# Kernel optimization log

Hardware: AMD Instinct MI355X
Metric: run time of the kernel (lower is better)

The kernel has to match this reference:

```python
import math
import jax
import jax.numpy as jnp
from jax import lax

D_MODEL = 1024
BATCH = 32
SEQ = 256
DEPTH = 4
DEC_BATCH = 8
DEC_SEQ = 2048
PAST_LEN = 256

GRID_W = 64
H_A = 4
HEAD_DIM_A = 128
A_WIDTH = H_A * HEAD_DIM_A
SHORT_CONV = 5
CHUNK = 64
S5_GROUP = 16
S5_STATE = 64
B_WIDTH = 512
S5_GROUPS = B_WIDTH // S5_GROUP
H_C = 8
QK_NOPE = 64
QK_ROPE = 32
V_HEAD = 64
Q_LORA = 384
KV_LORA = 256
C_WIDTH = H_C * V_HEAD
ROPE_BASE = 10000.0
Q_BLOCK = 128
N_BRANCH = 3
BRANCH_WIDTH = 512
D_FF = 2816
FFN_CONV = 3
NORM_EPS = 1e-6
IN_SPLITS = (3 * A_WIDTH, A_WIDTH, 2 * H_A, 2 * H_A, B_WIDTH, Q_LORA, KV_LORA, QK_ROPE, N_BRANCH * D_MODEL)
IN_WIDTH = 4 * A_WIDTH + 4 * H_A + B_WIDTH + Q_LORA + KV_LORA + QK_ROPE + N_BRANCH * D_MODEL


def rmsnorm(x, gain):
    xf = x.astype(jnp.float32)
    y = xf * lax.rsqrt(jnp.mean(xf * xf, axis=-1, keepdims=True) + NORM_EPS)
    return y * gain.astype(jnp.float32)


def l2norm(x):
    return x * lax.rsqrt(jnp.sum(x * x, axis=-1, keepdims=True) + NORM_EPS)


def dwconv_centred(x, w):
    width = w.shape[0]
    pad = width // 2
    length = x.shape[1]
    xp = jnp.pad(x, ((0, 0), (pad, pad), (0, 0)))
    return sum(xp[:, i:i + length] * w[i] for i in range(width))


def split_columns(t, widths):
    parts, start = [], 0
    for wd in widths:
        parts.append(t[..., start:start + wd])
        start += wd
    return parts


def modulation(cvec, w_mod, b_mod):
    m = jax.nn.silu(cvec.astype(jnp.float32)) @ w_mod.astype(jnp.float32) + b_mod.astype(jnp.float32)
    return [t[:, None, :] for t in jnp.split(m, 6, axis=-1)]


def axial_rope(length):
    rows = length // GRID_W
    row = jnp.repeat(jnp.arange(rows, dtype=jnp.float32), GRID_W)
    col = (jnp.arange(length) % GRID_W).astype(jnp.float32)
    n_freq = QK_ROPE // 4
    inv_freq = 1.0 / (ROPE_BASE ** (jnp.arange(n_freq, dtype=jnp.float32) / n_freq))
    ang = jnp.concatenate([row[:, None] * inv_freq, col[:, None] * inv_freq], axis=-1)
    return jnp.cos(ang), jnp.sin(ang)


def apply_rope(x, cos, sin):
    half = x.shape[-1] // 2
    x1, x2 = x[..., :half], x[..., half:]
    return jnp.concatenate([x1 * cos - x2 * sin, x2 * cos + x1 * sin], axis=-1)


def chunk_gated_delta(q, k, v, g, beta, s0):
    bsz, length, nh, dk = q.shape
    dv = v.shape[-1]
    n = length // CHUNK

    def chunks(t):
        return t.reshape(bsz, n, CHUNK, nh, t.shape[-1]).transpose(1, 0, 3, 2, 4)

    qc, kc, vc = chunks(q * dk ** -0.5), chunks(k), chunks(v)
    gc = jnp.cumsum(chunks(g[..., None])[..., 0], axis=-1)
    bc = chunks(beta[..., None])
    lower = jnp.tril(jnp.ones((CHUNK, CHUNK), dtype=bool))
    diff = gc[..., :, None] - gc[..., None, :]
    decay = jnp.where(lower, jnp.exp(jnp.where(lower, diff, 0.0)), 0.0)
    kb = kc * bc
    a_strict = jnp.einsum('nbhcd,nbhed->nbhce', kb, kc) * decay
    rhs = jnp.concatenate([vc * bc, kb * jnp.exp(gc)[..., None]], axis=-1)
    sol = lax.linalg.triangular_solve(a_strict, rhs, left_side=True, lower=True, unit_diagonal=True)
    u, w = sol[..., :dv], sol[..., dv:]
    qk = jnp.einsum('nbhcd,nbhed->nbhce', qc, kc) * decay

    def step(state, inp):
        q_i, k_i, u_i, w_i, g_i, qk_i = inp
        v_new = u_i - jnp.einsum('bhcd,bhdv->bhcv', w_i, state)
        o_i = (jnp.einsum('bhcd,bhdv->bhcv', q_i * jnp.exp(g_i)[..., None], state)
               + jnp.einsum('bhce,bhev->bhcv', qk_i, v_new))
        g_last = g_i[..., -1:]
        state = (state * jnp.exp(g_last)[..., None]
                 + jnp.einsum('bhcd,bhcv->bhdv', k_i * jnp.exp(g_last - g_i)[..., None], v_new))
        return state, o_i

    s_final, o = lax.scan(step, s0, (qc, kc, u, w, gc, qk))
    o = o.transpose(1, 0, 3, 2, 4).reshape(bsz, length, nh, dv)
    return o, s_final


def gated_deltanet(qkv, z, beta_logit, alpha_logit, conv_w, a_log, dt_bias, g_out, s0):
    f32 = jnp.float32
    bsz, length, _ = qkv.shape
    qkv = jax.nn.silu(dwconv_centred(qkv.astype(f32), conv_w.astype(f32)))
    q, k, v = jnp.split(qkv, 3, axis=-1)

    def heads(t):
        return t.reshape(bsz, length, H_A, HEAD_DIM_A)

    q, k, v = l2norm(heads(q)), l2norm(heads(k)), heads(v)
    beta = jax.nn.sigmoid(beta_logit.astype(f32))
    g = -jnp.exp(a_log.astype(f32)) * jax.nn.softplus(alpha_logit.astype(f32) + dt_bias.astype(f32))

    def flip(t):
        return jnp.flip(t, axis=1)

    o_f, s_f = chunk_gated_delta(q, k, v, g[:, :, 0], beta[:, :, 0], s0[:, 0])
    o_b, s_b = chunk_gated_delta(flip(q), flip(k), flip(v), flip(g[:, :, 1]), flip(beta[:, :, 1]), s0[:, 1])
    o = rmsnorm(o_f + flip(o_b), g_out) * jax.nn.silu(heads(z.astype(f32)))
    return o.reshape(bsz, length, A_WIDTH), jnp.stack([s_f, s_b], axis=1)


def s5_diag_scan(u, lam_bar, b_bar, h0):
    bu = jnp.einsum('blgc,gpc->blgp', u.astype(jnp.complex64), b_bar)
    bu = bu.at[:, 0].add(lam_bar * h0)
    a = jnp.broadcast_to(lam_bar, bu.shape)

    def combine(e1, e2):
        a1, b1 = e1
        a2, b2 = e2
        return a1 * a2, a2 * b1 + b2

    _, h = lax.associative_scan(combine, (a, bu), axis=1)
    return h


def s5_mixer(u, lam_re, lam_im, log_dt, b_re, b_im, c_re, c_im, d_skip, w_glu, b_glu, h0):
    f32 = jnp.float32
    bsz, length, _ = u.shape
    uf = u.astype(f32).reshape(bsz, length, S5_GROUPS, S5_GROUP)
    lam = lax.complex(lam_re.astype(f32), lam_im.astype(f32))
    lam_bar = jnp.exp(lam * jnp.exp(log_dt.astype(f32))[..., None])
    b_bar = ((lam_bar - 1.0) / lam)[..., None] * lax.complex(b_re.astype(f32), b_im.astype(f32))

    def flip(t):
        return jnp.flip(t, axis=1)

    h_f = s5_diag_scan(uf, lam_bar[0], b_bar[0], h0[:, 0])
    h_b = flip(s5_diag_scan(flip(uf), lam_bar[1], b_bar[1], h0[:, 1]))
    c_mat = lax.complex(c_re.astype(f32), c_im.astype(f32))
    y = (jnp.real(jnp.einsum('blgp,gcp->blgc', h_f + h_b, c_mat))
         + d_skip.astype(f32).reshape(S5_GROUPS, S5_GROUP) * uf)
    y = jax.nn.gelu(y.reshape(bsz, length, B_WIDTH))
    y = y * jax.nn.sigmoid(y @ w_glu.astype(f32) + b_glu.astype(f32))
    final = jnp.stack([h_f[:, -1], h_b[:, 0]], axis=1)
    return y, final


def mla_keys(ckv, k_rope, w_kv_b):
    bsz, length, _ = ckv.shape
    kv = (ckv @ w_kv_b).reshape(bsz, length, H_C, QK_NOPE + V_HEAD)
    k_nope, v = kv[..., :QK_NOPE], kv[..., QK_NOPE:]
    k_r = jnp.broadcast_to(k_rope[:, :, None, :], (bsz, length, H_C, QK_ROPE))
    return jnp.concatenate([k_nope, k_r], axis=-1), v


def blocked_attention(q, k, v):
    bsz, lq, nh, dqk = q.shape
    nb = lq // Q_BLOCK
    qb = q.reshape(bsz, nb, Q_BLOCK, nh, dqk).transpose(1, 0, 2, 3, 4)
    scale = dqk ** -0.5

    def one_block(q_blk):
        s = jnp.einsum('bqhd,bkhd->bhqk', q_blk, k) * scale
        p = jax.nn.softmax(s, axis=-1)
        return jnp.einsum('bhqk,bkhv->bqhv', p, v)

    o = lax.map(one_block, qb)
    return o.transpose(1, 0, 2, 3, 4).reshape(bsz, lq, nh, v.shape[-1])


def mla_mixer(qa, kva, krope, g_q_a, w_q_b, g_kv_a, w_kv_b, cache):
    f32 = jnp.float32
    bsz, length, _ = qa.shape
    q = (rmsnorm(qa, g_q_a) @ w_q_b.astype(f32)).reshape(bsz, length, H_C, QK_NOPE + QK_ROPE)
    ckv = rmsnorm(kva, g_kv_a)
    krope = krope.astype(f32)
    w_kv_b = w_kv_b.astype(f32)
    if cache is None:
        k, v = mla_keys(ckv, krope, w_kv_b)
    else:
        cache_ckv, cache_krope = cache
        cos, sin = axial_rope(length)
        q = jnp.concatenate([q[..., :QK_NOPE], apply_rope(q[..., QK_NOPE:], cos[:, None], sin[:, None])], axis=-1)
        k_lat, v_lat = mla_keys(ckv, apply_rope(krope, cos, sin), w_kv_b)
        k_ctx, v_ctx = mla_keys(cache_ckv.astype(f32), cache_krope.astype(f32), w_kv_b)
        k = jnp.concatenate([k_ctx, k_lat], axis=1)
        v = jnp.concatenate([v_ctx, v_lat], axis=1)
    o = blocked_attention(q, k, v)
    return o.reshape(bsz, length, C_WIDTH), ckv, krope


def token_mixers(h, lp, ctx):
    f32 = jnp.float32
    bsz, length, _ = h.shape
    proj = h @ lp['w_in'].astype(f32)
    a_qkv, a_z, a_beta, a_alpha, b_u, c_qa, c_kva, c_kr, gate_logit = split_columns(proj, IN_SPLITS)
    if ctx is None:
        s0 = jnp.zeros((bsz, 2, H_A, HEAD_DIM_A, HEAD_DIM_A), f32)
        h0 = jnp.zeros((bsz, 2, S5_GROUPS, S5_STATE), jnp.complex64)
        mla_cache = None
    else:
        st_delta, st_re, st_im, c_ckv, c_krope = ctx
        s0 = st_delta.astype(f32)
        h0 = lax.complex(st_re.astype(f32), st_im.astype(f32))
        mla_cache = (c_ckv, c_krope)
    o_a, s_delta = gated_deltanet(a_qkv, a_z, a_beta.reshape(bsz, length, 2, H_A),
                                  a_alpha.reshape(bsz, length, 2, H_A), lp['conv_qkv'], lp['a_log'],
                                  lp['dt_bias'], lp['g_delta_out'], s0)
    o_b, s_s5 = s5_mixer(b_u, lp['s5_lam_re'], lp['s5_lam_im'], lp['s5_log_dt'], lp['s5_b_re'], lp['s5_b_im'],
                         lp['s5_c_re'], lp['s5_c_im'], lp['s5_d'], lp['w_glu'], lp['b_glu'], h0)
    o_c, ckv, krope = mla_mixer(c_qa, c_kva, c_kr, lp['g_q_a'], lp['w_q_b'], lp['g_kv_a'], lp['w_kv_b'], mla_cache)
    branches = jnp.stack([o_a, o_b, o_c], axis=2)
    per_branch = jnp.einsum('blnw,nwd->blnd', branches, lp['w_branch'].astype(f32))
    gates = jax.nn.sigmoid(gate_logit.astype(f32)).reshape(bsz, length, N_BRANCH, D_MODEL)
    out = jnp.sum(gates * per_branch, axis=2) @ lp['w_out'].astype(f32)
    if ctx is None:
        return out, (s_delta, jnp.real(s_s5), jnp.imag(s_s5), ckv, krope)
    return out, None


def conv_mlp(h, w_up, conv_w, conv_b, w_down):
# ... rest of the reference not shown
```

## Files before the change

### kernel.hip

```cpp
#include <hip/hip_runtime.h>
#include <hip/hip_cooperative_groups.h>
#include <cstdio>
namespace cg = cooperative_groups;

#define DI __device__ __forceinline__
typedef __bf16 bf16;
using bf16x8 = __attribute__((ext_vector_type(8))) short;
using f32x4 = __attribute__((ext_vector_type(4))) float;
using f32x16 = __attribute__((ext_vector_type(16))) float;
typedef unsigned short u16;

constexpr int T_ = 24576, TP_ = 8192;
constexpr int NCH = 384;
constexpr long long O_SD = 25165824LL, O_S5RE = 41943040LL, O_S5IM = 42467328LL, O_CKV = 42991616LL, O_KR = 51380224LL;

constexpr size_t W_IN = 0;
constexpr size_t W_G = W_IN + 3328ull * 1024;
constexpr size_t W_QB = W_G + 3072ull * 1024;
constexpr size_t W_KVB = W_QB + 768ull * 384;
constexpr size_t W_GLU = W_KVB + 1024ull * 256;
constexpr size_t W_BR = W_GLU + 512ull * 512;
constexpr size_t W_OUT = W_BR + 1024ull * 1536;
constexpr size_t W_UP = W_OUT + 1024ull * 1024;
constexpr size_t W_DN = W_UP + 5632ull * 1024;
constexpr size_t W_LAYER = W_DN + 1024ull * 2816;

constexpr size_t al(size_t x) { return (x + 255) & ~(size_t)255; }
constexpr size_t B_W = 0;
constexpr size_t B_MODS = al(B_W + 4 * W_LAYER * 2);
constexpr size_t B_ROPE = al(B_MODS + 4ull * 9 * 6144 * 4);
constexpr size_t B_LAMB = al(B_ROPE + 2048ull * 32 * 4);
constexpr size_t B_LAM64 = al(B_LAMB + 4ull * 2 * 32 * 64 * 8);
constexpr size_t B_BBT = al(B_LAM64 + 4ull * 2 * 32 * 64 * 8);
constexpr size_t B_CMT = al(B_BBT + 4ull * 2 * 32 * 128 * 16 * 2);
constexpr size_t B_CKVC = al(B_CMT + 4ull * 32 * 16 * 128 * 2);
constexpr size_t B_H = al(B_CKVC + 4ull * 2048 * 256 * 2);
constexpr size_t B_QKV = al(B_H + (size_t)T_ * 1024 * 2);
constexpr size_t B_Z = al(B_QKV + (size_t)T_ * 1536 * 2);
constexpr size_t B_US5 = al(B_Z + (size_t)T_ * 512 * 2);
constexpr size_t B_QA = al(B_US5 + (size_t)T_ * 512 * 2);
constexpr size_t B_KVA = al(B_QA + (size_t)T_ * 384 * 2);
constexpr size_t B_MISC = al(B_KVA + (size_t)T_ * 256 * 2);
constexpr size_t B_QN = al(B_MISC + (size_t)T_ * 48 * 4);
constexpr size_t B_KN = al(B_QN + (size_t)T_ * 512 * 2);
constexpr size_t B_VV = al(B_KN + (size_t)T_ * 512 * 2);
constexpr size_t B_KT = al(B_VV + (size_t)T_ * 512 * 2);
constexpr size_t B_BG = al(B_KT + (size_t)T_ * 512 * 2);
constexpr size_t B_TM = al(B_BG + (size_t)T_ * 16 * 4);
constexpr size_t B_QKM = al(B_TM + (size_t)T_ * 512 * 2);
constexpr size_t B_GC = al(B_QKM + (size_t)T_ * 512 * 2);
constexpr size_t B_BC = al(B_GC + (size_t)NCH * 4 * 2 * 64 * 4);
constexpr size_t KB_P = 32ull * 8 * 256 * 96, KB_S = 8ull * 8 * 2304 * 96;
constexpr size_t VT_P = 32ull * 8 * 64 * 256, VT_S = 8ull * 8 * 64 * 2304;
constexpr size_t B_KB = al(B_BC + (size_t)NCH * 4 * 2 * 64 * 4);
constexpr size_t B_VT = al(B_KB + (KB_P + KB_S) * 2);
constexpr size_t B_QM = al(B_VT + (VT_P + VT_S) * 2);
constexpr size_t B_HEND = al(B_QM + (size_t)T_ * 768 * 2);
constexpr size_t B_HIN = al(B_HEND + (size_t)NCH * 32 * 2 * 64 * 8);
constexpr size_t B_Y5 = al(B_HIN + (size_t)NCH * 32 * 2 * 64 * 8);
constexpr size_t B_OC = al(B_Y5 + (size_t)T_ * 512 * 2);
constexpr size_t B_END = al(B_OC + (size_t)T_ * 512 * 2);
constexpr size_t B_OF = B_QKV;
constexpr size_t B_OB = B_QKV + (size_t)T_ * 512 * 2;
constexpr size_t B_MG = B_QKV;
constexpr size_t B_OA = B_QN;
constexpr size_t B_OB5 = B_KN;
constexpr size_t B_UP = B_QKV;
constexpr size_t B_ACT = B_KB;
static_assert(B_UP + (size_t)T_ * 5632 * 2 <= B_KB, "UP overlaps ACT");
static_assert(B_ACT + (size_t)T_ * 2816 * 2 <= B_END, "ACT too big");
constexpr size_t B_BAR = B_END;
constexpr size_t B_TOTAL = B_BAR + 256;
static_assert(B_TOTAL <= 768ull * 1024 * 1024, "workspace too big");

struct Params {
  const float* in[39];
  float* out;
  char* ws;
  unsigned* bar;
};

DI int otid() { int t = (int)__builtin_amdgcn_workitem_id_x(); asm volatile("" : "+v"(t)); return t; }
DI unsigned pack2(float a, float b) {
  typedef __attribute__((ext_vector_type(2))) __bf16 bf2;
  bf2 v; v[0] = (__bf16)a; v[1] = (__bf16)b;
  return __builtin_bit_cast(unsigned, v);
}
DI u16 f2bf(float a) { return (u16)(pack2(a, 0.f) & 0xffffu); }
DI float bf2f(u16 u) { return __uint_as_float(((unsigned)u) << 16); }
DI float blo(unsigned u) { return __uint_as_float(u << 16); }
DI float bhi(unsigned u) { return __uint_as_float(u & 0xffff0000u); }
DI float wave_sum(float v) {
#pragma unroll
  for (int o = 32; o > 0; o >>= 1) v += __shfl_xor(v, o);
  return v;
}
DI float sigmoidf_(float x) { return 1.f / (1.f + __expf(-x)); }
DI float siluf_(float x) { return x / (1.f + __expf(-x)); }
DI int tok_v(int t) { return t < TP_ ? 0 : 1 + ((t - TP_) >> 11); }
DI int crow(int r, int h2) { return (r & 3) + 8 * (r >> 2) + 4 * h2; }
DI bf16x8 mk8(unsigned a, unsigned b, unsigned c, unsigned d) {
  uint4 p = make_uint4(a, b, c, d);
  return __builtin_bit_cast(bf16x8, p);
}
DI bf16x8 pack_acc(const f32x16& x, int s) {
  return mk8(pack2(x[8 * s], x[8 * s + 1]), pack2(x[8 * s + 2], x[8 * s + 3]), pack2(x[8 * s + 4], x[8 * s + 5]),
             pack2(x[8 * s + 6], x[8 * s + 7]));
}
DI bf16x8 load_perm(const u16* rowptr, int s, int h2) {
  uint2 a = *(const uint2*)(rowptr + 16 * s + 4 * h2);
  uint2 b = *(const uint2*)(rowptr + 16 * s + 8 + 4 * h2);
  return mk8(a.x, a.y, b.x, b.y);
}
DI unsigned swap16(unsigned u) { return (u >> 16) | (u << 16); }
DI bf16x8 load_perm_rev(const u16* rowptr, int base, int s, int h2) {
  uint2 a = *(const uint2*)(rowptr + 60 - base - 16 * s - 4 * h2);
  uint2 b = *(const uint2*)(rowptr + 52 - base - 16 * s - 4 * h2);
  return mk8(swap16(a.y), swap16(a.x), swap16(b.y), swap16(b.x));
}
#define MFMA16(a, b, c) __builtin_amdgcn_mfma_f32_16x16x32_bf16((a), (b), (c), 0, 0, 0)
#define MFMA32(a, b, c) __builtin_amdgcn_mfma_f32_32x32x16_bf16((a), (b), (c), 0, 0, 0)

template <int NJ, bool SWAP = true>
DI void gemm_core(f32x4 (&acc)[4][NJ], const u16* __restrict__ A, int lda, const u16* __restrict__ B, int ldb, int K,
                  u16* sm) {
  const int tid = otid(), lane = tid & 63, w = tid >> 6, wr = w >> 1, wc = w & 1;
  const int fr = lane & 15, fq = lane >> 4;
  constexpr int RS = 136;
  const int lrow = tid >> 4, lkc = tid & 15;
  uint4 a0, a1, a2, a3, a4, a5, a6, a7, b0, b1, b2, b3, b4, b5, b6, b7;
  b4 = b5 = b6 = b7 = make_uint4(0, 0, 0, 0);
  const u16* ap = A + (size_t)lrow * lda + lkc * 8;
  const u16* bp = B + (size_t)lrow * ldb + lkc * 8;
  const int nk = K >> 7;
  u16* as = sm;
  u16* bs = sm + 128 * RS;
  {
    const int k0 = 0;
    a0 = *(const uint4*)(ap + (size_t)(0 * 16) * lda + k0);
    a1 = *(const uint4*)(ap + (size_t)(1 * 16) * lda + k0);
    a2 = *(const uint4*)(ap + (size_t)(2 * 16) * lda + k0);
    a3 = *(const uint4*)(ap + (size_t)(3 * 16) * lda + k0);
    a4 = *(const uint4*)(ap + (size_t)(4 * 16) * lda + k0);
    a5 = *(const uint4*)(ap + (size_t)(5 * 16) * lda + k0);
    a6 = *(const uint4*)(ap + (size_t)(6 * 16) * lda + k0);
    a7 = *(const uint4*)(ap + (size_t)(7 * 16) * lda + k0);
    b0 = *(const uint4*)(bp + (size_t)(0 * 16) * ldb + k0);
    b1 = *(const uint4*)(bp + (size_t)(1 * 16) * ldb + k0);
    b2 = *(const uint4*)(bp + (size_t)(2 * 16) * ldb + k0);
    b3 = *(const uint4*)(bp + (size_t)(3 * 16) * ldb + k0);
    if (NJ == 4) b4 = *(const uint4*)(bp + (size_t)(4 * 16) * ldb + k0);
    if (NJ == 4) b5 = *(const uint4*)(bp + (size_t)(5 * 16) * ldb + k0);
    if (NJ == 4) b6 = *(const uint4*)(bp + (size_t)(6 * 16) * ldb + k0);
    if (NJ == 4) b7 = *(const uint4*)(bp + (size_t)(7 * 16) * ldb + k0);
  }
  for (int kt = 0; kt < nk; ++kt) {
    __syncthreads();
    *(uint4*)(as + (lrow + 0 * 16) * RS + lkc * 8) = a0;
    *(uint4*)(as + (lrow + 1 * 16) * RS + lkc * 8) = a1;
    *(uint4*)(as + (lrow + 2 * 16) * RS + lkc * 8) = a2;
    *(uint4*)(as + (lrow + 3 * 16) * RS + lkc * 8) = a3;
    *(uint4*)(as + (lrow + 4 * 16) * RS + lkc * 8) = a4;
    *(uint4*)(as + (lrow + 5 * 16) * RS + lkc * 8) = a5;
    *(uint4*)(as + (lrow + 6 * 16) * RS + lkc * 8) = a6;
    *(uint4*)(as + (lrow + 7 * 16) * RS + lkc * 8) = a7;
    *(uint4*)(bs + (lrow + 0 * 16) * RS + lkc * 8) = b0;
    *(uint4*)(bs + (lrow + 1 * 16) * RS + lkc * 8) = b1;
    *(uint4*)(bs + (lrow + 2 * 16) * RS + lkc * 8) = b2;
    *(uint4*)(bs + (lrow + 3 * 16) * RS + lkc * 8) = b3;
    if (NJ == 4) *(uint4*)(bs + (lrow + 4 * 16) * RS + lkc * 8) = b4;
    if (NJ == 4) *(uint4*)(bs + (lrow + 5 * 16) * RS + lkc * 8) = b5;
    if (NJ == 4) *(uint4*)(bs + (lrow + 6 * 16) * RS + lkc * 8) = b6;
    if (NJ == 4) *(uint4*)(bs + (lrow + 7 * 16) * RS + lkc * 8) = b7;
    __syncthreads();
    {
      const int k0 = (kt + 1 < nk ? kt + 1 : kt) * 128;
    a0 = *(const uint4*)(ap + (size_t)(0 * 16) * lda + k0);
    a1 = *(const uint4*)(ap + (size_t)(1 * 16) * lda + k0);
    a2 = *(const uint4*)(ap + (size_t)(2 * 16) * lda + k0);
    a3 = *(const uint4*)(ap + (size_t)(3 * 16) * lda + k0);
    a4 = *(const uint4*)(ap + (size_t)(4 * 16) * lda + k0);
    a5 = *(const uint4*)(ap + (size_t)(5 * 16) * lda + k0);
    a6 = *(const uint4*)(ap + (size_t)(6 * 16) * lda + k0);
    a7 = *(const uint4*)(ap + (size_t)(7 * 16) * lda + k0);
    b0 = *(const uint4*)(bp + (size_t)(0 * 16) * ldb + k0);
    b1 = *(const uint4*)(bp + (size_t)(1 * 16) * ldb + k0);
    b2 = *(const uint4*)(bp + (size_t)(2 * 16) * ldb + k0);
    b3 = *(const uint4*)(bp + (size_t)(3 * 16) * ldb + k0);
    if (NJ == 4) b4 = *(const uint4*)(bp + (size_t)(4 * 16) * ldb + k0);
    if (NJ == 4) b5 = *(const uint4*)(bp + (size_t)(5 * 16) * ldb + k0);
    if (NJ == 4) b6 = *(const uint4*)(bp + (size_t)(6 * 16) * ldb + k0);
    if (NJ == 4) b7 = *(const uint4*)(bp + (size_t)(7 * 16) * ldb + k0);
    }
    __builtin_amdgcn_s_setprio(1);
#pragma unroll
    for (int ks = 0; ks < 4; ++ks) {
      bf16x8 af[4], bfr[NJ];
#pragma unroll
      for (int i = 0; i < 4; ++i) af[i] = *(const bf16x8*)(as + (wr * 64 + i * 16 + fr) * RS + ks * 32 + fq * 8);
#pragma unroll
      for (int j = 0; j < NJ; ++j) bfr[j] = *(const bf16x8*)(bs + (wc * NJ * 16 + j * 16 + fr) * RS + ks * 32 + fq * 8);
#pragma unroll
      for (int i = 0; i < 4; ++i)
#pragma unroll
        for (int j = 0; j < NJ; ++j) acc[i][j] = SWAP ? MFMA16(bfr[j], af[i], acc[i][j]) : MFMA16(af[i], bfr[j], acc[i][j]);
    }
    __builtin_amdgcn_s_setprio(0);
  }
}
template <int NJ>
DI void zero_acc(f32x4 (&acc)[4][NJ]) {
#pragma unroll
  for (int i = 0; i < 4; ++i)
#pragma unroll
    for (int j = 0; j < NJ; ++j) acc[i][j] = f32x4{0.f, 0.f, 0.f, 0.f};
}
#define EPI_LOOP(NJ_)                                                              \
  const int e_lane = otid() & 63, e_w = otid() >> 6;                               \
  const int e_wr = e_w >> 1, e_wc = e_w & 1, e_fr = e_lane & 15, e_fq = e_lane >> 4; \
  _Pragma("unroll") for (int i = 0; i < 4; ++i)                                    \
  _Pragma("unroll") for (int j = 0; j < NJ_; ++j)
#define EROW (e_wr * 64 + i * 16 + e_fr)
#define ECOL4(NJ_) (e_wc * NJ_ * 16 + j * 16 + e_fq * 4)
DI uint2 pack4(const f32x4& v) { return make_uint2(pack2(v[0], v[1]), pack2(v[2], v[3])); }

// ... 698 lines not shown
        const float4 g4 = *(const float4*)(gcl + 32 * mi + 8 * a + 4 * h2);
        Vn[mi][4 * a + 0] *= __expf(glast - g4.x); Vn[mi][4 * a + 1] *= __expf(glast - g4.y);
        Vn[mi][4 * a + 2] *= __expf(glast - g4.z); Vn[mi][4 * a + 3] *= __expf(glast - g4.w);
      }
      Vsb[mi][0] = pack_acc(Vn[mi], 0); Vsb[mi][1] = pack_acc(Vn[mi], 1);
    }
    const float eg = __expf(glast);
#pragma unroll
    for (int t = 0; t < 4; ++t) {
#pragma unroll
      for (int r = 0; r < 16; ++r) S[t][r] *= eg;
      const u16* ktrow = KTs + (32 * t + n) * 72;
#pragma unroll
      for (int mi = 0; mi < 2; ++mi)
#pragma unroll
        for (int s = 0; s < 2; ++s) {
          bf16x8 a = dir ? load_perm_rev(ktrow, 32 * mi, s, h2) : load_perm(ktrow + 32 * mi, s, h2);
          S[t] = MFMA32(a, Vsb[mi][s], S[t]);
        }
      SCHED_FENCE();
    }
  }
  if (seq < 32) {
    float* so = p.out + O_SD + ((size_t)((seq * 4 + l) * 2 + dir) * 4 + h) * 16384;
#pragma unroll
    for (int t = 0; t < 4; ++t)
#pragma unroll
      for (int r = 0; r < 16; ++r) so[(size_t)(32 * t + crow(r, h2)) * 128 + dvc] = S[t][r];
  }
}

DI void attn_tile(const Params& p, int seq, int head, int qb, u16* sm) {
  const int lane = otid() & 63, w = otid() >> 6;
  const int n = lane & 31, h2 = lane >> 5;
  int tq0, nkeys; size_t kbo, vto;
  if (seq < 32) { tq0 = seq * 256 + qb * 128 + w * 32; nkeys = 256; kbo = (size_t)(seq * 8 + head) * 256 * 96; vto = (size_t)(seq * 8 + head) * 64 * 256; }
  else { const int s = seq - 32; tq0 = TP_ + s * 2048 + qb * 128 + w * 32; nkeys = 2304; kbo = KB_P + (size_t)(s * 8 + head) * 2304 * 96; vto = VT_P + (size_t)(s * 8 + head) * 64 * 2304; }
  const u16* kb = (const u16*)(p.ws + B_KB) + kbo;
  const u16* vt = (const u16*)(p.ws + B_VT) + vto;
  const u16* qm = (const u16*)(p.ws + B_QM) + (size_t)(tq0 + n) * 768 + head * 96;
  bf16x8 qf[6];
#pragma unroll
  for (int ks = 0; ks < 6; ++ks) qf[ks] = *(const bf16x8*)(qm + ks * 16 + h2 * 8);
  f32x16 O[2];
#pragma unroll
  for (int r = 0; r < 16; ++r) { O[0][r] = 0.f; O[1][r] = 0.f; }
  float mrun = -1e30f, lsum = 0.f;
  const int nkt = nkeys >> 6;
  constexpr int KST = 104, VST = 72, STG = 64 * KST + 64 * VST;
  const int tid_ = otid();
  uint4 rk0, rk1, rk2, rv0, rv1;
  const int kc0 = tid_, kc1 = tid_ + 256, kc2 = tid_ + 512;
  const u16* kg0 = kb + (size_t)(kc0 / 12) * 96 + (kc0 % 12) * 8;
  const u16* kg1 = kb + (size_t)(kc1 / 12) * 96 + (kc1 % 12) * 8;
  const u16* kg2 = kb + (size_t)(kc2 / 12) * 96 + (kc2 % 12) * 8;
  const u16* vg0 = vt + (size_t)(tid_ >> 3) * nkeys + (tid_ & 7) * 8;
  const u16* vg1 = vt + (size_t)((tid_ + 256) >> 3) * nkeys + (tid_ & 7) * 8;
  const int kl0 = (kc0 / 12) * KST + (kc0 % 12) * 8, kl1 = (kc1 / 12) * KST + (kc1 % 12) * 8, kl2 = (kc2 / 12) * KST + (kc2 % 12) * 8;
  const int vl0 = (tid_ >> 3) * VST + (tid_ & 7) * 8, vl1 = ((tid_ + 256) >> 3) * VST + (tid_ & 7) * 8;
#define AT_GLOAD(kt_) do { rk0 = *(const uint4*)(kg0 + (size_t)(kt_) * 6144); rk1 = *(const uint4*)(kg1 + (size_t)(kt_) * 6144); \
    rk2 = *(const uint4*)(kg2 + (size_t)(kt_) * 6144); rv0 = *(const uint4*)(vg0 + (kt_) * 64); rv1 = *(const uint4*)(vg1 + (kt_) * 64); } while (0)
#define AT_SSTORE(st_) do { u16* ks2_ = sm + (st_) * STG; u16* vs2_ = ks2_ + 64 * KST; \
    *(uint4*)(ks2_ + kl0) = rk0; *(uint4*)(ks2_ + kl1) = rk1; *(uint4*)(ks2_ + kl2) = rk2; *(uint4*)(vs2_ + vl0) = rv0; *(uint4*)(vs2_ + vl1) = rv1; } while (0)
  __syncthreads();
  AT_GLOAD(0); AT_SSTORE(0);
  __syncthreads();
  for (int kt = 0; kt < nkt; ++kt) {
    const bool more = kt + 1 < nkt;
    if (more) AT_GLOAD(kt + 1);
    const u16* ks_ = sm + (kt & 1) * STG;
    const u16* vs_ = ks_ + 64 * KST;
    f32x16 St[2];
#pragma unroll
    for (int sub = 0; sub < 2; ++sub) {
#pragma unroll
      for (int r = 0; r < 16; ++r) St[sub][r] = 0.f;
      const u16* kr = ks_ + (sub * 32 + n) * KST + h2 * 8;
#pragma unroll
      for (int ks = 0; ks < 6; ++ks) St[sub] = MFMA32(*(const bf16x8*)(kr + ks * 16), qf[ks], St[sub]);
    }
    float mx = St[0][0];
#pragma unroll
    for (int r = 0; r < 16; ++r) { mx = fmaxf(mx, St[0][r]); mx = fmaxf(mx, St[1][r]); }
    mx = fmaxf(mx, __shfl_xor(mx, 32));
    const float mnew = fmaxf(mrun, mx);
    const float alpha = exp2f(mrun - mnew);
    mrun = mnew;
    float ps = 0.f;
#pragma unroll
    for (int sub = 0; sub < 2; ++sub)
#pragma unroll
      for (int r = 0; r < 16; ++r) { float e = exp2f(St[sub][r] - mnew); St[sub][r] = e; ps += e; }
    lsum = lsum * alpha + ps;
#pragma unroll
    for (int r = 0; r < 16; ++r) { O[0][r] *= alpha; O[1][r] *= alpha; }
#pragma unroll
    for (int sub = 0; sub < 2; ++sub)
#pragma unroll
      for (int s = 0; s < 2; ++s) {
        const bf16x8 pb = pack_acc(St[sub], s);
#pragma unroll
        for (int dt = 0; dt < 2; ++dt)
          O[dt] = MFMA32(load_perm(vs_ + (dt * 32 + n) * VST + sub * 32, s, h2), pb, O[dt]);
      }
    if (more) AT_SSTORE((kt + 1) & 1);
    __syncthreads();
  }
  lsum += __shfl_xor(lsum, 32);
  const float inv = 1.f / lsum;
  u16* oc = (u16*)(p.ws + B_OC) + (size_t)(tq0 + n) * 512 + head * 64;
#pragma unroll
  for (int dt = 0; dt < 2; ++dt)
#pragma unroll
    for (int a = 0; a < 4; ++a) {
      const int dv = dt * 32 + 8 * a + 4 * h2;
      *(uint2*)(oc + dv) = make_uint2(pack2(O[dt][4 * a] * inv, O[dt][4 * a + 1] * inv), pack2(O[dt][4 * a + 2] * inv, O[dt][4 * a + 3] * inv));
    }
}

DI void delta_out_tile(const Params& p, int l, int tile) {
  const int lane = otid() & 63, w = otid() >> 6;
  const u16* of = (const u16*)(p.ws + B_OF);
  const u16* ob = (const u16*)(p.ws + B_OB);
  const u16* z = (const u16*)(p.ws + B_Z);
  u16* oa = (u16*)(p.ws + B_OA);
  const float g0 = p.in[17][l * 128 + 2 * lane], g1 = p.in[17][l * 128 + 2 * lane + 1];
#pragma unroll 1
  for (int q = 0; q < 16; ++q) {
    const size_t t = (size_t)tile * 16 + w * 4 + (q >> 2);
    const int hh = q & 3;
    const size_t off = t * 512 + hh * 128 + 2 * lane;
    unsigned a = *(const unsigned*)(of + off), b = *(const unsigned*)(ob + off), zz = *(const unsigned*)(z + off);
    float o0 = blo(a) + blo(b), o1 = bhi(a) + bhi(b);
    float ss = wave_sum(o0 * o0 + o1 * o1);
    float rstd = rsqrtf(ss * (1.f / 128.f) + 1e-6f);
    float y0 = o0 * rstd * g0 * siluf_(blo(zz)), y1 = o1 * rstd * g1 * siluf_(bhi(zz));
    *(unsigned*)(oa + off) = pack2(y0, y1);
  }
}

DI void grid_barrier(unsigned* bar, unsigned target) {
  asm volatile("s_waitcnt vmcnt(0) lgkmcnt(0)" ::: "memory");
  __syncthreads();
  if (otid() == 0) {
    __builtin_amdgcn_fence(__ATOMIC_RELEASE, "agent");
    asm volatile("s_waitcnt vmcnt(0)" ::: "memory");
    __hip_atomic_fetch_add(bar, 1u, __ATOMIC_RELAXED, __HIP_MEMORY_SCOPE_AGENT);
    while (__hip_atomic_load(bar, __ATOMIC_RELAXED, __HIP_MEMORY_SCOPE_AGENT) < target) __builtin_amdgcn_s_sleep(5);
    __builtin_amdgcn_fence(__ATOMIC_ACQUIRE, "agent");
    asm volatile("s_waitcnt vmcnt(0)" ::: "memory");
  }
  __syncthreads();
}
#define GSYNC() do { bar_target += gridDim.x; grid_barrier(p.bar, bar_target); } while (0)
#ifndef ONLY
#define PH(n) 1
#else
#define PH(n) ((n) == ONLY || (n) / 100 == ONLY || (n) == ONLY / 100)
#endif
__global__ void __launch_bounds__(256, 2) mega(Params p) {
  cg::grid_group grid = cg::this_grid();
  __shared__ __attribute__((aligned(16))) char smem_raw[73728];
  u16* sm = (u16*)smem_raw;
  float* smf = (float*)smem_raw;
  const int nb = gridDim.x, bid = blockIdx.x;
  unsigned bar_target = 0;
  grid.sync();

  if (PH(0)) {
    const int tid = otid();
    for (int j = bid; j < 4 * CJ8; j += nb) conv_job(p, j / CJ8, j % CJ8, smf);
    for (int j = bid; j < 4 * 96; j += nb) mods_tile(p, j / 96, j % 96, smf);
    for (int j = bid; j < 64; j += nb) s5pre_tile(p, j);
    {
      const float4* xp = (const float4*)p.in[0];
      const float4* xs = (const float4*)p.in[1];
      float4* o = (float4*)p.out;
      const size_t nP = (size_t)TP_ * 256, nT = (size_t)T_ * 256;
      for (size_t i = (size_t)bid * 256 + tid; i < nT; i += (size_t)nb * 256) o[i] = i < nP ? xp[i] : xs[i - nP];
    }
    {
      float* rope = (float*)(p.ws + B_ROPE);
      for (int i = bid * 256 + tid; i < 2048 * 16; i += nb * 256) {
        const int pos = i >> 4, f = i & 15;
        const float invf = 1.f / powf(10000.f, (float)(f & 7) * 0.125f);
        const float ang = (f < 8 ? (float)(pos >> 6) : (float)(pos & 63)) * invf;
        float sn, cs;
        sincosf(ang, &sn, &cs);
        rope[i * 2] = cs; rope[i * 2 + 1] = sn;
      }
    }
    {
      u16* cc = (u16*)(p.ws + B_CKVC);
      for (int i = bid * 256 + tid; i < 8 * 4 * 256 * 256 / 2; i += nb * 256) {
        const int e = i * 2;
        const int c = e & 255, pos = (e >> 8) & 255, l = (e >> 16) & 3, b = e >> 18;
        float2 v = *(const float2*)(p.in[5] + e);
        *(unsigned*)(cc + ((size_t)(l * 2048 + b * 256 + pos)) * 256 + c) = pack2(v.x, v.y);
      }
    }
  }
  GSYNC();

  for (int l = 0; l < 4; ++l) {
    const u16* WL = (const u16*)(p.ws + B_W) + (size_t)l * W_LAYER;
    const float* mods = (const float*)(p.ws + B_MODS);
    if (PH(1)) norm_phase(p, l, 0, 1, p.in[11] + l * 1024);
    GSYNC();
    if (PH(2)) gemm_in_phase(p, l, sm);
    GSYNC();
    if (PH(3)) {
      for (int j = bid; j < NCH; j += nb) delta_prep_tile(p, l, j, sm);
      for (int j = bid; j < T_ / 4; j += nb) mla_prep_tile(p, l, j);
      for (int j = bid; j < 256; j += nb) cache_rope_tile(p, l, j);
      for (int j = bid; j < NCH * 16; j += nb) s5_chunk_tile(p, l, j >> 4, j & 15, 0, sm);
    }
    GSYNC();
    if (PH(4)) {
      const int tid = otid();
      if (PH(400)) for (int j = bid; j < NCH * 2; j += nb) delta_local_tile(p, j, smf);
      if (PH(410)) for (int j = bid; j < 192 * 6; j += nb) {
          const int q = j, mt = q / 6, nt = q % 6;
          f32x4 acc[4][4];
          zero_acc<4>(acc);
          gemm_core<4>(acc, (const u16*)(p.ws + B_QA) + (size_t)mt * 128 * 384, 384, WL + W_QB + (size_t)nt * 128 * 384, 384, 384, sm);
          u16* qm = (u16*)(p.ws + B_QM);
          const float qs = 0.10206207261596575f * 1.4426950408889634f;
          const float* rope = (const float*)(p.ws + B_ROPE);
          const int e_lane = tid & 63, e_w = tid >> 6, e_wr = e_w >> 1, e_wc = e_w & 1, e_fr = e_lane & 15, e_fq = e_lane >> 4;
          const bool is_s = (mt * 128 >= TP_);
#pragma unroll
          for (int i = 0; i < 4; ++i) {
            const int row = mt * 128 + e_wr * 64 + i * 16 + e_fr;
            f32x4 vals[4];
#pragma unroll
            for (int jj = 0; jj < 4; ++jj) vals[jj] = acc[i][jj];
            if (is_s) {
              const int pos = (row - TP_) & 2047;
              const float4 cs0 = *(const float4*)(rope + (size_t)(pos * 16 + e_fq * 4) * 2);
              const float4 cs1 = *(const float4*)(rope + (size_t)(pos * 16 + e_fq * 4) * 2 + 4);
              const float cs[4] = {cs0.x, cs0.z, cs1.x, cs1.z}, sn[4] = {cs0.y, cs0.w, cs1.y, cs1.w};
#pragma unroll
              for (int jj = 0; jj < 4; jj += 2) {
                const int gt = (nt * 128 + e_wc * 64) / 16 + jj;
                if (gt % 6 == 4) {
#pragma unroll
                  for (int r = 0; r < 4; ++r) {
                    const float x1 = vals[jj][r], x2 = vals[jj + 1][r];
                    vals[jj][r] = x1 * cs[r] - x2 * sn[r];
                    vals[jj + 1][r] = x2 * cs[r] + x1 * sn[r];
                  }
                }
              }
            }
#pragma unroll
            for (int jj = 0; jj < 4; ++jj) {
              f32x4 o; o[0] = vals[jj][0] * qs; o[1] = vals[jj][1] * qs; o[2] = vals[jj][2] * qs; o[3] = vals[jj][3] * qs;
              *(uint2*)(qm + (size_t)row * 768 + nt * 128 + e_wc * 64 + jj * 16 + e_fq * 4) = pack4(o);
            }
          }
      }
      if (PH(420)) for (int j = bid; j < 208 * 8; j += nb) {
          const int q = j, mt = q >> 3, head = q & 7;
          f32x4 acc[4][4];
          zero_acc<4>(acc);
          const u16* A = mt < 192 ? (const u16*)(p.ws + B_KVA) + (size_t)mt * 128 * 256
                                  : (const u16*)(p.ws + B_CKVC) + ((size_t)l * 2048 + (size_t)(mt - 192) * 128) * 256;
          gemm_core<4, false>(acc, A, 256, WL + W_KVB + (size_t)head * 128 * 256, 256, 256, sm);
          int key0, nkeys; size_t kbo, vto;
          if (mt < 64) { const int seq = mt >> 1; key0 = (mt & 1) * 128; nkeys = 256; kbo = (size_t)(seq * 8 + head) * 256 * 96; vto = (size_t)(seq * 8 + head) * 64 * 256; }
          else if (mt < 192) { const int s = (mt - 64) >> 4; key0 = 256 + ((mt - 64) & 15) * 128; nkeys = 2304; kbo = KB_P + (size_t)(s * 8 + head) * 2304 * 96; vto = VT_P + (size_t)(s * 8 + head) * 64 * 2304; }
          else { const int s = (mt - 192) >> 1; key0 = ((mt - 192) & 1) * 128; nkeys = 2304; kbo = KB_P + (size_t)(s * 8 + head) * 2304 * 96; vto = VT_P + (size_t)(s * 8 + head) * 64 * 2304; }
          u16* kb = (u16*)(p.ws + B_KB) + kbo;
          u16* vt = (u16*)(p.ws + B_VT) + vto;
          const int e_lane = tid & 63, e_w = tid >> 6, e_wr = e_w >> 1, e_wc = e_w & 1, e_fr = e_lane & 15, e_fq = e_lane >> 4;
#pragma unroll
          for (int i = 0; i < 4; ++i)
#pragma unroll
            for (int jj = 0; jj < 4; ++jj) {
              const int key = key0 + e_wr * 64 + i * 16 + e_fq * 4;
              const int c = jj * 16 + e_fr;
              if (e_wc == 0) {
#pragma unroll
                for (int r = 0; r < 4; ++r) kb[(size_t)(key + r) * 96 + c] = f2bf(acc[i][jj][r]);
              } else {
                *(uint2*)(vt + (size_t)c * nkeys + key) = make_uint2(pack2(acc[i][jj][0], acc[i][jj][1]), pack2(acc[i][jj][2], acc[i][jj][3]));
              }
            }
      }
      if (PH(430)) for (int j = bid; j < 640; j += nb) s5_carry_tile(p, l, j);
    }
    GSYNC();
    if (PH(5)) {
      if (PH(500)) for (int j = bid; j < 320; j += nb) delta_scan_tile(p, l, j, sm);
      if (PH(510)) for (int j = bid; j < 1536; j += nb) {
        if (j < 1024) attn_tile(p, 32 + (j >> 7), (j >> 4) & 7, j & 15, sm);
        else { const int q = j - 1024; attn_tile(p, q >> 4, (q >> 1) & 7, q & 1, sm); }
      }
      if (PH(530)) for (int j = bid; j < NCH * 8; j += nb) {
        s5_chunk_tile(p, l, j >> 3, (j & 7) * 2, 1, sm);
        s5_chunk_tile(p, l, j >> 3, (j & 7) * 2 + 1, 1, sm);
      }
    }
    GSYNC();
    if (PH(6)) {
      for (int j = bid; j < T_ / 16; j += nb) delta_out_tile(p, l, j);
      for (int j = bid; j < 192 * 4; j += nb) {
        {
          const int q = j, mt = q >> 2, nt = q & 3;
          f32x4 acc[4][4];
          zero_acc<4>(acc);
          const u16* y5 = (const u16*)(p.ws + B_Y5);
          gemm_core<4>(acc, y5 + (size_t)mt * 128 * 512, 512, WL + W_GLU + (size_t)nt * 128 * 512, 512, 512, sm);
          u16* ob5 = (u16*)(p.ws + B_OB5);
          const float* bgl = p.in[27] + l * 512;
          EPI_LOOP(4) {
            const size_t row = mt * 128 + EROW; const int col = nt * 128 + ECOL4(4);
            const uint2 yy = *(const uint2*)(y5 + row * 512 + col);
            const float4 bb = *(const float4*)(bgl + col);
            f32x4 o;
// ... 27 lines not shown
#pragma unroll
              for (int r = 0; r < 4; ++r) mer[i][jj][r] += sigmoidf_(ag[i][jj][r]) * ab[i][jj][r];
        }
        EPI_LOOP(2) { *(uint2*)(mg + (size_t)(mt * 128 + EROW) * 1024 + nt * 64 + ECOL4(2)) = pack4(mer[i][j]); }
      }
    }
    GSYNC();
    if (PH(8)) {
      const u16* mg = (const u16*)(p.ws + B_MG);
      for (int j = bid; j < 192 * 8; j += nb) {
        const int mt = j >> 3, nt = j & 7;
        f32x4 acc[4][4];
        zero_acc<4>(acc);
        gemm_core<4>(acc, mg + (size_t)mt * 128 * 1024, 1024, WL + W_OUT + (size_t)nt * 128 * 1024, 1024, 1024, sm);
        const float* gm = mods + (size_t)(l * 9 + tok_v(mt * 128)) * 6144 + 2 * 1024;
        EPI_LOOP(4) {
          const size_t row = mt * 128 + EROW; const int col = nt * 128 + ECOL4(4);
          float4* xp_ = (float4*)(p.out + row * 1024 + col);
          float4 xv = *xp_; const float4 gg = *(const float4*)(gm + col);
          xv.x += gg.x * acc[i][j][0]; xv.y += gg.y * acc[i][j][1]; xv.z += gg.z * acc[i][j][2]; xv.w += gg.w * acc[i][j][3];
          *xp_ = xv;
        }
      }
    }
    GSYNC();
    if (PH(9)) norm_phase(p, l, 3, 4, p.in[12] + l * 1024);
    GSYNC();
    if (PH(10)) {
      const u16* H = (const u16*)(p.ws + B_H);
      u16* up = (u16*)(p.ws + B_UP);
      for (int j = bid; j < 192 * 44; j += nb) {
        const int mt = j / 44, nt = j % 44;
        f32x4 acc[4][4];
        zero_acc<4>(acc);
        gemm_core<4>(acc, H + (size_t)mt * 128 * 1024, 1024, WL + W_UP + (size_t)nt * 128 * 1024, 1024, 1024, sm);
        EPI_LOOP(4) { *(uint2*)(up + (size_t)(mt * 128 + EROW) * 5632 + nt * 128 + ECOL4(4)) = pack4(acc[i][j]); }
      }
    }
    GSYNC();
    if (PH(11)) {
      const int tid = otid();
      const u16* up = (const u16*)(p.ws + B_UP);
      u16* act = (u16*)(p.ws + B_ACT);
      const float* cw = p.in[35] + (size_t)l * 3 * 5632;
      const float* cb = p.in[36] + (size_t)l * 5632;
      constexpr int TG = 16;
      for (int it = bid * 256 + tid; it < (T_ / TG) * 352; it += nb * 256) {
        const int t0 = (it / 352) * TG, c8 = (it % 352) * 8;
        int pos0, L;
        if (t0 < TP_) { pos0 = t0 & 255; L = 256; } else { pos0 = (t0 - TP_) & 2047; L = 2048; }
        float wg[3][8], wv[3][8], bgv[8], bvv[8];
#pragma unroll
        for (int d = 0; d < 3; ++d) {
          const float4 g0 = *(const float4*)(cw + d * 5632 + c8), g1 = *(const float4*)(cw + d * 5632 + c8 + 4);
          const float4 v0 = *(const float4*)(cw + d * 5632 + 2816 + c8), v1 = *(const float4*)(cw + d * 5632 + 2816 + c8 + 4);
          wg[d][0] = g0.x; wg[d][1] = g0.y; wg[d][2] = g0.z; wg[d][3] = g0.w; wg[d][4] = g1.x; wg[d][5] = g1.y; wg[d][6] = g1.z; wg[d][7] = g1.w;
          wv[d][0] = v0.x; wv[d][1] = v0.y; wv[d][2] = v0.z; wv[d][3] = v0.w; wv[d][4] = v1.x; wv[d][5] = v1.y; wv[d][6] = v1.z; wv[d][7] = v1.w;
        }
        {
          const float4 g0 = *(const float4*)(cb + c8), g1 = *(const float4*)(cb + c8 + 4);
          const float4 v0 = *(const float4*)(cb + 2816 + c8), v1 = *(const float4*)(cb + 2816 + c8 + 4);
          bgv[0] = g0.x; bgv[1] = g0.y; bgv[2] = g0.z; bgv[3] = g0.w; bgv[4] = g1.x; bgv[5] = g1.y; bgv[6] = g1.z; bgv[7] = g1.w;
          bvv[0] = v0.x; bvv[1] = v0.y; bvv[2] = v0.z; bvv[3] = v0.w; bvv[4] = v1.x; bvv[5] = v1.y; bvv[6] = v1.z; bvv[7] = v1.w;
        }
        uint4 g0r = make_uint4(0, 0, 0, 0), v0r = g0r, g1r, v1r, g2r, v2r;
        if (pos0 > 0) { const u16* rp = up + (size_t)(t0 - 1) * 5632; g0r = *(const uint4*)(rp + c8); v0r = *(const uint4*)(rp + 2816 + c8); }
        { const u16* rp = up + (size_t)t0 * 5632; g1r = *(const uint4*)(rp + c8); v1r = *(const uint4*)(rp + 2816 + c8); }
#pragma unroll 4
        for (int o = 0; o < TG; ++o) {
          g2r = make_uint4(0, 0, 0, 0); v2r = g2r;
          if (pos0 + o + 1 < L) { const u16* rp = up + (size_t)(t0 + o + 1) * 5632; g2r = *(const uint4*)(rp + c8); v2r = *(const uint4*)(rp + 2816 + c8); }
          const unsigned ga[3][4] = {{g0r.x, g0r.y, g0r.z, g0r.w}, {g1r.x, g1r.y, g1r.z, g1r.w}, {g2r.x, g2r.y, g2r.z, g2r.w}};
          const unsigned va[3][4] = {{v0r.x, v0r.y, v0r.z, v0r.w}, {v1r.x, v1r.y, v1r.z, v1r.w}, {v2r.x, v2r.y, v2r.z, v2r.w}};
          float res[8];
#pragma unroll
          for (int e = 0; e < 8; ++e) {
            float g = bgv[e], v = bvv[e];
#pragma unroll
            for (int d = 0; d < 3; ++d) {
              const float xg = (e & 1) ? bhi(ga[d][e >> 1]) : blo(ga[d][e >> 1]);
              const float xv = (e & 1) ? bhi(va[d][e >> 1]) : blo(va[d][e >> 1]);
              g += wg[d][e] * xg; v += wv[d][e] * xv;
            }
            res[e] = siluf_(g) * v;
          }
          *(uint4*)(act + (size_t)(t0 + o) * 2816 + c8) = make_uint4(pack2(res[0], res[1]), pack2(res[2], res[3]), pack2(res[4], res[5]), pack2(res[6], res[7]));
          g0r = g1r; v0r = v1r; g1r = g2r; v1r = v2r;
        }
      }
    }
    GSYNC();
    if (PH(12)) {
      const u16* act = (const u16*)(p.ws + B_ACT);
      for (int j = bid; j < 192 * 8; j += nb) {
        const int mt = j >> 3, nt = j & 7;
        f32x4 acc[4][4];
        zero_acc<4>(acc);
        gemm_core<4>(acc, act + (size_t)mt * 128 * 2816, 2816, WL + W_DN + (size_t)nt * 128 * 2816, 2816, 2816, sm);
        const float* gf = mods + (size_t)(l * 9 + tok_v(mt * 128)) * 6144 + 5 * 1024;
        EPI_LOOP(4) {
          const size_t row = mt * 128 + EROW; const int col = nt * 128 + ECOL4(4);
          float4* xp_ = (float4*)(p.out + row * 1024 + col);
          float4 xv = *xp_; const float4 gg = *(const float4*)(gf + col);
          xv.x += gg.x * acc[i][j][0]; xv.y += gg.y * acc[i][j][1]; xv.z += gg.z * acc[i][j][2]; xv.w += gg.w * acc[i][j][3];
          *xp_ = xv;
        }
      }
    }
    GSYNC();
  }
  if (PH(13)) {
    const int tid = otid();
    const int lane = tid & 63, w = tid >> 6;
    const float* gfin = p.in[38];
    for (int tile = bid; tile < T_ / 4; tile += nb) {
      const int t = tile * 4 + w;
      float4* xr = (float4*)(p.out + (size_t)t * 1024);
      float4 v[4];
      float ss = 0.f;
#pragma unroll
      for (int j = 0; j < 4; ++j) { v[j] = xr[lane + 64 * j]; ss += v[j].x * v[j].x + v[j].y * v[j].y + v[j].z * v[j].z + v[j].w * v[j].w; }
      ss = wave_sum(ss);
      const float rstd = rsqrtf(ss * (1.f / 1024.f) + 1e-6f);
#pragma unroll
      for (int j = 0; j < 4; ++j) {
        float4 g = *(const float4*)(gfin + (lane + 64 * j) * 4);
        xr[lane + 64 * j] = make_float4(v[j].x * rstd * g.x, v[j].y * rstd * g.y, v[j].z * rstd * g.z, v[j].w * rstd * g.w);
      }
    }
  }
}

extern "C" void kernel_launch(void* const* d_in, const int* in_sizes, int n_in, void* d_out, int out_size,
                              void* d_ws, size_t ws_size, hipStream_t stream) {
  static int grid_blocks = 0;
  if (!grid_blocks) {
    int dev = 0, cus = 0, per_cu = 0;
    (void)hipGetDevice(&dev);
    (void)hipDeviceGetAttribute(&cus, hipDeviceAttributeMultiprocessorCount, dev);
    (void)hipOccupancyMaxActiveBlocksPerMultiprocessor(&per_cu, mega, 256, 0);
    if (per_cu > 2) per_cu = 2;
    if (per_cu < 1) per_cu = 1;
    grid_blocks = cus * per_cu;
  }
  if (ws_size < B_TOTAL || n_in < 39) {
    fprintf(stderr, "workspace too small: %zu < %zu\n", ws_size, (size_t)B_END);
    return;
  }
  Params p{};
  for (int i = 0; i < 39; ++i) p.in[i] = (const float*)d_in[i];
  p.out = (float*)d_out;
  p.ws = (char*)d_ws;
  p.bar = (unsigned*)((char*)d_ws + B_BAR);
  (void)hipMemsetAsync(p.bar, 0, 256, stream);
  void* args[] = {&p};
  hipError_t e = hipLaunchCooperativeKernel((void*)mega, dim3(grid_blocks), dim3(256), args, 0, stream);
  if (e != hipSuccess) fprintf(stderr, "cooperative launch failed: %s (grid %d)\n", hipGetErrorString(e), grid_blocks);
}
```

Before: 13.25 ms.

## Use hierarchical per-XCD grid barrier instead of flat global atomic counter

```diff
diff --git a/kernel.hip b/kernel.hip
--- a/kernel.hip
+++ b/kernel.hip
@@ -70,7 +70,7 @@
 static_assert(B_UP + (size_t)T_ * 5632 * 2 <= B_KB, "UP overlaps ACT");
 static_assert(B_ACT + (size_t)T_ * 2816 * 2 <= B_END, "ACT too big");
 constexpr size_t B_BAR = B_END;
-constexpr size_t B_TOTAL = B_BAR + 256;
+constexpr size_t B_TOTAL = B_BAR + 4096;
 static_assert(B_TOTAL <= 768ull * 1024 * 1024, "workspace too big");
 
 struct Params {
@@ -1075,7 +1075,25 @@
   }
   __syncthreads();
 }
-#define GSYNC() do { bar_target += gridDim.x; grid_barrier(p.bar, bar_target); } while (0)
+#define GSYNC_FLAT() do { bar_target += gridDim.x; grid_barrier(p.bar, bar_target); } while (0)
+DI unsigned xcc_id() { return (unsigned)__builtin_amdgcn_s_getreg((3 << 11) | 20) & 0xFu; }
+DI void grid_barrier_xcd(unsigned* bar, unsigned xid, unsigned gen, unsigned xcnt, unsigned npres) {
+  asm volatile("s_waitcnt vmcnt(0) lgkmcnt(0)" ::: "memory");
+  __syncthreads();
+  if (otid() == 0) {
+    const unsigned old = __hip_atomic_fetch_add(bar + 64 + 32 * xid, 1u, __ATOMIC_RELAXED, __HIP_MEMORY_SCOPE_AGENT);
+    if (old + 1 == gen * xcnt) {
+      __builtin_amdgcn_fence(__ATOMIC_RELEASE, "agent");
+      asm volatile("s_waitcnt vmcnt(0)" ::: "memory");
+      __hip_atomic_fetch_add(bar + 32, 1u, __ATOMIC_RELAXED, __HIP_MEMORY_SCOPE_AGENT);
+    }
+    while (__hip_atomic_load(bar + 32, __ATOMIC_RELAXED, __HIP_MEMORY_SCOPE_AGENT) < gen * npres) __builtin_amdgcn_s_sleep(5);
+    __builtin_amdgcn_fence(__ATOMIC_ACQUIRE, "agent");
+    asm volatile("s_waitcnt vmcnt(0)" ::: "memory");
+  }
+  __syncthreads();
+}
+#define GSYNC() do { ++bar_gen; grid_barrier_xcd(p.bar, bx_id, bar_gen, bx_cnt, bx_np); } while (0)
 #ifndef ONLY
 #define PH(n) 1
 #else
@@ -1087,8 +1105,22 @@
   u16* sm = (u16*)smem_raw;
   float* smf = (float*)smem_raw;
   const int nb = gridDim.x, bid = blockIdx.x;
-  unsigned bar_target = 0;
+  unsigned bar_target = 0, bar_gen = 0;
   grid.sync();
+  const unsigned bx_id = xcc_id() & 7u;
+  unsigned bx_cnt = 1, bx_np = 1;
+  {
+    if (otid() == 0) __hip_atomic_fetch_add(p.bar + 16 + bx_id, 1u, __ATOMIC_RELAXED, __HIP_MEMORY_SCOPE_AGENT);
+    GSYNC_FLAT();
+    unsigned np = 0;
+#pragma unroll
+    for (unsigned x = 0; x < 8; ++x) {
+      const unsigned c = __hip_atomic_load(p.bar + 16 + x, __ATOMIC_RELAXED, __HIP_MEMORY_SCOPE_AGENT);
+      if (c > 0) ++np;
+      if (x == bx_id) bx_cnt = c;
+    }
+    bx_np = np;
+  }
 
   if (PH(0)) {
     const int tid = otid();
@@ -1422,7 +1454,7 @@
   p.out = (float*)d_out;
   p.ws = (char*)d_ws;
   p.bar = (unsigned*)((char*)d_ws + B_BAR);
-  (void)hipMemsetAsync(p.bar, 0, 256, stream);
+  (void)hipMemsetAsync(p.bar, 0, 4096, stream);
   void* args[] = {&p};
   hipError_t e = hipLaunchCooperativeKernel((void*)mega, dim3(grid_blocks), dim3(256), args, 0, stream);
   if (e != hipSuccess) fprintf(stderr, "cooperative launch failed: %s (grid %d)\n", hipGetErrorString(e), grid_blocks);
```

After: 11.72 ms. -11.6%, faster.
